# Performance work log

Measured on AMD Instinct MI355X. Metric: run time of the kernel, lower is better.

## Reference

```python
"""One layer of a bidirectional hybrid encoder trunk with parallel head groups.

x: (BATCH, SEQ, D_MODEL) float32 -> y: (BATCH, SEQ, D_MODEL).
  h = x + W_out [ FourierGroups(P_f) ; gMLPGroups(P_g) ],  P = RMSNorm(x) W_in
  h = h + W_down relu(RMSNorm(h) W_up)^2
  y = RMSNorm(h)
"""
import jax, jax.numpy as jnp
from jax import lax


D_MODEL = 2048
BATCH = 8
SEQ = 2048
DEPTH = 1

MIX_WIDTH = D_MODEL
GROUP_DIM = 128
FOURIER_WIDTH = MIX_WIDTH // 2
GMLP_WIDTH = MIX_WIDTH - FOURIER_WIDTH
N_FOURIER_GROUPS = FOURIER_WIDTH // GROUP_DIM
N_GMLP_HEADS = GMLP_WIDTH // GROUP_DIM
IN_PROJ_WIDTH = FOURIER_WIDTH + 2 * GMLP_WIDTH
CHUNK = 128
D_FF = 4 * D_MODEL
EPS = 1e-6


def rmsnorm(x, g):
    xf = x.astype(jnp.float32)
    y = xf * lax.rsqrt(jnp.mean(xf * xf, axis=-1, keepdims=True) + EPS)
    return (y * g.astype(jnp.float32)).astype(x.dtype)


def fourier_groups(a, w_f):
    B, S, _ = a.shape
    a4 = a.reshape(B, S, N_FOURIER_GROUPS, GROUP_DIM).astype(jnp.float32)
    f = jnp.real(jnp.fft.fft2(a4, axes=(1, 3), norm="ortho")).astype(a.dtype)
    y = jnp.einsum('bsgc,gcd->bsgd', f, w_f)
    return y.reshape(B, S, FOURIER_WIDTH)


def gmlp_groups(z, g_v, w_s, b_s):
    B, S, _ = z.shape
    z = jax.nn.gelu(z, approximate=False)
    u, v = z[..., :GMLP_WIDTH], z[..., GMLP_WIDTH:]
    v = rmsnorm(v.reshape(B, S, N_GMLP_HEADS, GROUP_DIM), g_v)
    v = v.reshape(B, S // CHUNK, CHUNK, N_GMLP_HEADS, GROUP_DIM)
    s = jnp.einsum('hpq,bnqhd->bnphd', w_s, v) + b_s.T[None, None, :, :, None]
    return u * s.reshape(B, S, GMLP_WIDTH)


def setup_inputs(seed: int = 0) -> dict:
    key = jax.random.key(seed)
    ks = jax.random.split(key, 14)
    f32 = jnp.float32
    x = jax.random.normal(ks[0], (BATCH, SEQ, D_MODEL), f32)
    norm_mix_g = 1.0 + 0.05 * jax.random.normal(ks[1], (D_MODEL,), f32)
    w_in = jax.random.normal(ks[2], (D_MODEL, IN_PROJ_WIDTH), f32) * D_MODEL ** -0.5
    fourier_w = jax.random.normal(ks[3], (N_FOURIER_GROUPS, GROUP_DIM, GROUP_DIM), f32) * GROUP_DIM ** -0.5
    gmlp_v_g = 1.0 + 0.05 * jax.random.normal(ks[4], (N_GMLP_HEADS, GROUP_DIM), f32)
    gmlp_ws = jax.random.normal(ks[5], (N_GMLP_HEADS, CHUNK, CHUNK), f32) * CHUNK ** -0.5
    gmlp_b = 1.0 + 0.01 * jax.random.normal(ks[6], (N_GMLP_HEADS, CHUNK), f32)
    w_out = jax.random.normal(ks[7], (MIX_WIDTH, D_MODEL), f32) * MIX_WIDTH ** -0.5
    norm_mlp_g = 1.0 + 0.05 * jax.random.normal(ks[8], (D_MODEL,), f32)
    w_up = jax.random.normal(ks[9], (D_MODEL, D_FF), f32) * D_MODEL ** -0.5
    w_down = jax.random.normal(ks[10], (D_FF, D_MODEL), f32) * D_FF ** -0.5
    norm_final_g = 1.0 + 0.05 * jax.random.normal(ks[11], (D_MODEL,), f32)
    return {"x": x, "norm_mix_g": norm_mix_g, "w_in": w_in, "fourier_w": fourier_w,
            "gmlp_v_g": gmlp_v_g, "gmlp_ws": gmlp_ws, "gmlp_b": gmlp_b, "w_out": w_out,
            "norm_mlp_g": norm_mlp_g, "w_up": w_up, "w_down": w_down,
            "norm_final_g": norm_final_g}


def reference(x, norm_mix_g, w_in, fourier_w, gmlp_v_g, gmlp_ws, gmlp_b, w_out,
              norm_mlp_g, w_up, w_down, norm_final_g):
    h = x
    for _ in range(DEPTH):
        p = jnp.einsum('bsd,de->bse', rmsnorm(h, norm_mix_g), w_in)
        y_f = fourier_groups(p[..., :FOURIER_WIDTH], fourier_w)
        y_g = gmlp_groups(p[..., FOURIER_WIDTH:], gmlp_v_g, gmlp_ws, gmlp_b)
        mix = jnp.concatenate([y_f, y_g], axis=-1)
        h = h + jnp.einsum('bse,ed->bsd', mix, w_out)
        a = jnp.einsum('bsd,df->bsf', rmsnorm(h, norm_mlp_g), w_up)
        h = h + jnp.einsum('bsf,fd->bsd', jnp.square(jax.nn.relu(a)), w_down)
    return rmsnorm(h, norm_final_g)
```

## Files before the change

kernel.hip:

```cpp
#include <hip/hip_runtime.h>
#include <hip/hip_cooperative_groups.h>
#include <cstdio>
#include <cstdint>
namespace cg = cooperative_groups;

#define LAS __attribute__((address_space(3)))
#define GAS __attribute__((address_space(1)))
typedef unsigned short bf16_t;
typedef short bf16x8 __attribute__((ext_vector_type(8)));
typedef float f32x4 __attribute__((ext_vector_type(4)));
typedef float f32x2 __attribute__((ext_vector_type(2)));
typedef unsigned u32x4 __attribute__((ext_vector_type(4)));

constexpr int DM = 2048, SEQ = 2048, NB = 8, MT = NB * SEQ;
constexpr int FW = 1024, NIN = 3072, DFF = 8192;
constexpr float EPS = 1e-6f;

constexpr size_t MiB = 1u << 20;
constexpr size_t WS_RSX = 0, WS_SSH = 64 * 1024, WS_SSH2 = 128 * 1024;
constexpr size_t WS_BAR = 256 * 1024;
constexpr size_t WS_PCNT = 320 * 1024;
constexpr size_t WS_IGMIX = 384 * 1024, WS_IGMLP = 400 * 1024;
constexpr size_t WS_YA = 576 * 1024;
constexpr size_t WS_Y1024 = 512 * 1024;
constexpr size_t WS_GT = 1 * MiB;
constexpr size_t WS_WIN = 2 * MiB;
constexpr size_t WS_WOUT = 14 * MiB;
constexpr size_t WS_WUP = 22 * MiB;
constexpr size_t WS_WDN = 54 * MiB;
constexpr size_t WS_DFT = 86 * MiB;
constexpr size_t WS_XG = 102 * MiB;
constexpr size_t WS_PF = 166 * MiB;
constexpr size_t WS_U = 198 * MiB;
constexpr size_t WS_VT = 230 * MiB;
constexpr size_t WS_B12 = 262 * MiB;
constexpr size_t WS_MIX = 326 * MiB;
constexpr size_t WS_ACT = 166 * MiB;
constexpr size_t WS_END = 422 * MiB;

constexpr int BM = 256, BK = 64, HALF = 128, HTB = HALF * BK * 2, STAGE_BYTES = 8 * HTB, NXCD = 8, WGM = 8;
constexpr int LDS_BYTES = 147456;

__host__ __device__ __forceinline__ int lds_byte(int r, int c) { const int st = (r >> 4) * 2 + (c >> 5), rr = r & 15, cc = c & 31, ob = rr * 64 + cc * 2; return st * 1024 + (ob ^ (((ob >> 9) & 1) << 5)); }
__host__ __device__ __forceinline__ void stage_rc(int b, int& R, int& C) { const int st = b / 1024, sb = b % 1024, swz = sb ^ (((sb >> 9) & 1) << 5); R = (st >> 1) * 16 + swz / 64; C = (st & 1) * 32 + (swz % 64) / 2; }
__host__ __device__ __forceinline__ int perm32(int rho) { const int n = rho >> 4, i = rho & 15; return 8 * (i >> 2) + 4 * n + (i & 3); }

struct Unit { int pm, pn, ty; };
struct Gemm { int lda, ldb, K; int ksA = BK * 2, ksB = BK * 2; };

struct StaticOrder {
    int nM, nN, nwg, G, c;
    __device__ void init(int M, int N, int G_, int c_) { nM = M / BM; nN = N / BM; nwg = nM * nN; G = G_; c = c_; }
    __device__ bool next(int i, Unit& u) const {
        const long L = (long)i * G + c; if (L >= nwg) return false;
        int wgid = (int)L; { const int q = nwg / NXCD, r = nwg % NXCD, xcd = wgid % NXCD, off = wgid / NXCD; wgid = (xcd < r ? xcd * (q + 1) : r * (q + 1) + (xcd - r) * q) + off; }
        const int nig = WGM * nN, gid = wgid / nig, fm = gid * WGM, gsz = (nM - fm) < WGM ? (nM - fm) : WGM;
        u.pm = fm + ((wgid % nig) % gsz); u.pn = (wgid % nig) / gsz; u.ty = 0; return true;
    }
};

__device__ __forceinline__ unsigned cvt_pk_bf16(float lo, float hi) { unsigned r; asm volatile("v_cvt_pk_bf16_f32 %0, %1, %2" : "=v"(r) : "v"(lo), "v"(hi)); return r; }
__device__ __forceinline__ float bf2f(unsigned short b) { return __builtin_bit_cast(float, ((unsigned)b) << 16); }
__device__ __forceinline__ f32x2 gelu_pk(f32x2 v) {
    const f32x2 av = __builtin_elementwise_abs(v), d = av * 0.2316418882f + 1.0f;
    f32x2 t; t.x = __builtin_amdgcn_rcpf(d.x); t.y = __builtin_amdgcn_rcpf(d.y);
    f32x2 q = t * 0.5307027145f + (-0.7265760135f); q = q * t + 0.7107068705f; q = q * t + (-0.142248368f); q = q * t + 0.127414796f; q = q * t;
    const f32x2 s = (v * v) * (-0.72134752044f);
    f32x2 e; e.x = __builtin_amdgcn_exp2f(s.x); e.y = __builtin_amdgcn_exp2f(s.y);
    const f32x2 m = v * (q * e), r = v - m;
    f32x2 o; o.x = v.x < 0.f ? m.x : r.x; o.y = v.y < 0.f ? m.y : r.y; return o;
}
__device__ __forceinline__ f32x4 gelu4(f32x4 v) { f32x2 a = gelu_pk((f32x2){v[0], v[1]}), b = gelu_pk((f32x2){v[2], v[3]}); return (f32x4){a.x, a.y, b.x, b.y}; }
__device__ __forceinline__ u32x4 pack8(f32x4 v0, f32x4 v1) { u32x4 w; w.x = cvt_pk_bf16(v0[0], v0[1]); w.y = cvt_pk_bf16(v0[2], v0[3]); w.z = cvt_pk_bf16(v1[0], v1[1]); w.w = cvt_pk_bf16(v1[2], v1[3]); return w; }

__device__ __forceinline__ int lane_id() { int l; asm volatile("v_mbcnt_lo_u32_b32 %0, -1, 0\n\tv_mbcnt_hi_u32_b32 %0, -1, %0" : "=v"(l)); return l; }
#define XB_TMO      128
#define XB_XCNT(j)  (256  + 64 * (j))
#define XB_XSUB(j)  (1280 + 64 * (j))
#define XB_XGEN(j)  (2304 + 64 * (j))
#define XB_TOP      3328
#define XB_TOPGEN   3392
#define XCD_BAR_WORDS 3456
#define XB_SPIN_CAP (1u << 20)
__device__ __forceinline__ unsigned xb_ld(unsigned* p)              { return __hip_atomic_load(p, __ATOMIC_RELAXED, __HIP_MEMORY_SCOPE_AGENT); }
__device__ __forceinline__ unsigned xb_add(unsigned* p, unsigned v) { return __hip_atomic_fetch_add(p, v, __ATOMIC_RELAXED, __HIP_MEMORY_SCOPE_AGENT); }
__device__ __forceinline__ unsigned xb_xcc_id() { return (unsigned)__builtin_amdgcn_s_getreg((3 << 11) | 20) & 0xFu; }
#define XB_SPIN(cond, bar) do { unsigned _sp = 0; while (cond) { __builtin_amdgcn_s_sleep(1); \
    if ((++_sp & 255u) == 0u) { if (xb_ld(&(bar)[XB_TMO])) break; if (_sp > XB_SPIN_CAP) { atomicAdd(&(bar)[XB_TMO], 1u); break; } } } } while (0)
__device__ __forceinline__ void xcd_barrier_complete(unsigned* bar, unsigned x, unsigned G, unsigned& nloc, unsigned& nx) {
    unsigned sum, cnt, mine, sp = 0u;
    for (;;) {
        sum = 0u; cnt = 0u; mine = 0u;
#pragma unroll
        for (unsigned j = 0; j < 16; ++j) { const unsigned c = xb_ld(&bar[XB_XCNT(j)]); sum += c; cnt += (c > 0u) ? 1u : 0u; mine = (j == x) ? c : mine; }
        if (sum == G) break;
        __builtin_amdgcn_s_sleep(1);
        if ((++sp & 255u) == 0u) { if (xb_ld(&bar[XB_TMO])) break; if (sp > XB_SPIN_CAP) { atomicAdd(&bar[XB_TMO], 1u); break; } }
    }
    nloc = mine > 0u ? mine : 1u; nx = cnt > 0u ? cnt : 1u;
}
__device__ __forceinline__ void xcd_barrier(unsigned* bar, unsigned x, volatile LAS unsigned* st, unsigned G, int tid) {
    asm volatile("s_waitcnt vmcnt(0)" ::: "memory");
    __syncthreads();
    if (tid == 0) {
        __builtin_amdgcn_s_waitcnt(0);
        unsigned nloc = st[0], nx = st[1];
        if (nloc == 0u) { xcd_barrier_complete(bar, x, G, nloc, nx); st[0] = nloc; st[1] = nx; }
        const unsigned old = xb_add(&bar[XB_XSUB(x)], 1u);
        const unsigned gen = old / nloc;
        if (old + 1u == (gen + 1u) * nloc) {
            __builtin_amdgcn_fence(__ATOMIC_RELEASE, "agent");
            asm volatile("s_waitcnt vmcnt(0)" ::: "memory");
            const unsigned og = xb_add(&bar[XB_TOP], 1u);
            const unsigned tg = og / nx;
            if (og + 1u == (tg + 1u) * nx) xb_add(&bar[XB_TOPGEN], 1u);
            else XB_SPIN(xb_ld(&bar[XB_TOPGEN]) == tg, bar);
            __builtin_amdgcn_fence(__ATOMIC_ACQUIRE, "agent");
            xb_add(&bar[XB_XGEN(x)], 1u);
            asm volatile("s_waitcnt vmcnt(0)" ::: "memory");
        } else {
            XB_SPIN(xb_ld(&bar[XB_XGEN(x)]) == gen, bar);
            __builtin_amdgcn_fence(__ATOMIC_ACQUIRE, "agent");
            asm volatile("s_waitcnt vmcnt(0)" ::: "memory");
        }
    }
    __syncthreads();
}

struct SchedStd {
    StaticOrder so; const char* A; const char* B; size_t ta, tb;
    __device__ __forceinline__ bool next(int i, Unit& u) const { return so.next(i, u); }
    __device__ __forceinline__ void ptrs(const Unit& u, const char*& a, const char*& b) const { a = A + (size_t)u.pm * ta; b = B + (size_t)u.pn * tb; }
};
struct SchedIn {
    int c; const char* XG; const char* W;
    __device__ __forceinline__ bool next(int i, Unit& u) const { if (i >= 3) return false; const int x = c & 7, j = c >> 3, jj = j & 7, ct = j >> 3; u.pn = ct;
        if (jj < 4) { u.pm = 8 * x + jj + (i == 1 ? 4 : 0); u.ty = i == 0 ? 0 : (i == 1 ? 3 : 1); }
        else        { u.pm = 8 * x + jj - (i == 2 ? 4 : 0); u.ty = i == 0 ? 1 : 2; }
        return true; }
    __device__ __forceinline__ void ptrs(const Unit& u, const char*& a, const char*& b) const {
        const int wt = (u.ty == 1 ? 4 : (u.ty == 2 ? 8 : 0)) + u.pn;
        const char* xa = XG + (size_t)u.pm * (size_t)(256 * DM * 2); const char* wb = W + (size_t)wt * (size_t)(256 * DM * 2);
        if (u.ty == 1) { a = xa; b = wb; } else { a = wb; b = xa; }
    }
};
typedef f32x4 Acc[2][2][4][2];

struct EpiIn {
    static constexpr bool PERM = true;
    bf16_t* AT; bf16_t* U; bf16_t* VT; const float* rstd; float* ya;
    __device__ __forceinline__ void operator()(const Acc& acc, const Unit& u, int wr, int wc, int fr_, int fq_) const {
        int fr = fr_, fq = fq_; asm volatile("" : "+v"(fr), "+v"(fq));
        if (u.ty == 1) {
            const int row0 = u.pm * BM + wr * 64 + fr, col0 = u.pn * BM + wc * 32 + 8 * fq;
#pragma unroll
            for (int ai = 0; ai < 2; ++ai)
#pragma unroll
                for (int m = 0; m < 4; ++m) { const int r = row0 + ai * HALF + m * 16; const float rs = rstd[r]; bf16_t* rowp = U + (size_t)r * FW + col0;
#pragma unroll
                    for (int bj = 0; bj < 2; ++bj) { f32x4 v0 = gelu4(acc[ai][bj][m][0] * rs), v1 = gelu4(acc[ai][bj][m][1] * rs);
                        *(u32x4*)(rowp + bj * HALF) = pack8(v0, v1); } }
        } else {
            const int col0 = u.pm * BM + wc * 32 + 8 * fq;
            f32x4 rs[2][2];
#pragma unroll
            for (int bj = 0; bj < 2; ++bj)
#pragma unroll
                for (int n = 0; n < 2; ++n) rs[bj][n] = *(const f32x4*)(rstd + col0 + bj * HALF + 4 * n);
            if (u.ty == 2) {
#pragma unroll
                for (int ai = 0; ai < 2; ++ai)
#pragma unroll
                    for (int m = 0; m < 4; ++m) { const int hh = u.pn * 2 + ai, dd = wr * 64 + m * 16 + fr;
                        const int r5 = dd & 31, frag = (((wc * 4 + (dd >> 5)) * 2 + ((r5 >> 2) & 1)) * 64 + fq * 16 + (r5 >> 3) * 4 + (r5 & 3)) * 8;
#pragma unroll
                        for (int bj = 0; bj < 2; ++bj) { f32x4 v0 = gelu4(acc[ai][bj][m][0] * rs[bj][0]), v1 = gelu4(acc[ai][bj][m][1] * rs[bj][1]);
                            *(u32x4*)(VT + (size_t)((u.pm * 2 + bj) * 8 + hh) * 16384 + frag) = pack8(v0, v1); } }
            } else {
                const int b = u.pm >> 3, s0 = (u.pm & 7) * BM + wc * 32 + 8 * fq;
#pragma unroll
                for (int ai = 0; ai < 2; ++ai) {
                    u32x4 pw[4][2];
                    if (u.ty == 3) {
#pragma unroll
                        for (int m = 0; m < 4; ++m)
#pragma unroll
                            for (int bj = 0; bj < 2; ++bj) pw[m][bj] = *(const u32x4*)(AT + (size_t)((b * 8 + u.pn * 2 + ai) * 128 + wr * 64 + m * 16 + fr) * SEQ + s0 - 1024 + bj * HALF);
                        asm volatile("" ::: "memory");
                    }
#pragma unroll
                    for (int m = 0; m < 4; ++m) { const int n = (b * 8 + u.pn * 2 + ai) * 128 + wr * 64 + m * 16 + fr; bf16_t* rowp = AT + (size_t)n * SEQ + s0; float t = 0.f;
#pragma unroll
                        for (int bj = 0; bj < 2; ++bj) { const f32x4 a0 = acc[ai][bj][m][0] * rs[bj][0], a1 = acc[ai][bj][m][1] * rs[bj][1];
                            t += ((a0[0] - a0[1]) + (a0[2] - a0[3])) + ((a1[0] - a1[1]) + (a1[2] - a1[3]));
                            if (u.ty == 0) *(u32x4*)(rowp + bj * HALF) = pack8(a0, a1);
                            else { f32x4 p0, p1;
                                p0[0] = __builtin_bit_cast(float, pw[m][bj].x << 16); p0[1] = __builtin_bit_cast(float, pw[m][bj].x & 0xffff0000u); p0[2] = __builtin_bit_cast(float, pw[m][bj].y << 16); p0[3] = __builtin_bit_cast(float, pw[m][bj].y & 0xffff0000u);
                                p1[0] = __builtin_bit_cast(float, pw[m][bj].z << 16); p1[1] = __builtin_bit_cast(float, pw[m][bj].z & 0xffff0000u); p1[2] = __builtin_bit_cast(float, pw[m][bj].w << 16); p1[3] = __builtin_bit_cast(float, pw[m][bj].w & 0xffff0000u);
                                *(u32x4*)(rowp - 1024 + bj * HALF) = pack8(p0 + a0, p1 + a1);
                                *(u32x4*)(rowp + bj * HALF) = pack8(p0 - a0, p1 - a1); } }
                        t += __shfl_xor(t, 16); t += __shfl_xor(t, 32);
                        if (fq == 0) unsafeAtomicAdd(ya + n, t); }
                    asm volatile("" ::: "memory");
                }
            }
        }
    }
};
struct SchedPair {
    int w, NW; const char* D; const char* B;
    __device__ __forceinline__ bool next(int i, Unit& u) const { const int pi = w + (i >> 1) * NW; if (pi >= 128) return false; const int x = pi & 7, j = pi >> 3; u.pm = j & 3; u.pn = x * 4 + (j >> 2); u.ty = i & 1; return true; }
    __device__ __forceinline__ void ptrs(const Unit& u, const char*& a, const char*& b) const { a = D + (size_t)u.pm * (256 * 2048 * 2) + u.ty * 2048; b = B + (size_t)u.pn * (256 * 2048 * 2) + (u.pm >> 1) * 2048; }
};
struct EpiDftZ {
    static constexpr bool PERM = true;
    bf16_t* Z;
    __device__ __forceinline__ void operator()(const Acc& acc, const Unit& u, int wr, int wc, int fr_, int fq_) const {
        int fr = fr_, fq = fq_; asm volatile("" : "+v"(fr), "+v"(fq));
        bf16_t* zb = Z + (size_t)(u.pn * 4 + u.pm) * (2 * 256 * 256) + u.ty * 128 + wc * 32 + 8 * fq;
#pragma unroll
        for (int ai = 0; ai < 2; ++ai)
#pragma unroll
            for (int m = 0; m < 4; ++m) { const int r = ai * HALF + wr * 64 + m * 16 + fr;
#pragma unroll
                for (int bj = 0; bj < 2; ++bj) *(u32x4*)(zb + (size_t)(bj * 256 + r) * 256) = pack8(acc[ai][bj][m][0], acc[ai][bj][m][1]); }
    }
};
struct SchedPost {
    int w, NW; const char* Z; const char* GP;
    __device__ __forceinline__ bool next(int i, Unit& u) const { const int pi = w + (i >> 1) * NW; if (pi >= 128) return false; const int x = pi & 7, j = pi >> 3; u.pm = j & 3; u.pn = x * 4 + (j >> 2); u.ty = i & 1; return true; }
    __device__ __forceinline__ void ptrs(const Unit& u, const char*& a, const char*& b) const { a = Z + (size_t)((u.pn * 4 + u.pm) * 2 + u.ty) * (256 * 256 * 2); b = GP + (size_t)((u.pn & 3) * 2 + u.ty) * (256 * 256 * 2); }
};
struct EpiPost {
    static constexpr bool PERM = true;
    bf16_t* MIX;
    __device__ __forceinline__ void operator()(const Acc& acc, const Unit& u, int wr, int wc, int fr_, int fq_) const {
        int fr = fr_, fq = fq_; asm volatile("" : "+v"(fr), "+v"(fq));
        const int b = u.pn >> 2, col0 = ((u.pn & 3) * 2 + u.ty) * 128 + wc * 32 + 8 * fq;
#pragma unroll
        for (int ai = 0; ai < 2; ++ai)
#pragma unroll
            for (int m = 0; m < 4; ++m) { const int rr = (u.pm & 1) * BM + ai * HALF + wr * 64 + m * 16 + fr, k = 2 * rr + (u.pm >> 1);
                *(u32x4*)(MIX + (size_t)(b * SEQ + k) * DM + col0) = pack8(acc[ai][0][m][0], acc[ai][0][m][1]);
                if (k != 0) *(u32x4*)(MIX + (size_t)(b * SEQ + SEQ - k) * DM + col0) = pack8(acc[ai][1][m][0], acc[ai][1][m][1]); }
    }
};
struct EpiOut {
    static constexpr bool PERM = true;
    bf16_t* XGH; const float* igmix; const float* gmlp; float* ss;
    __device__ __forceinline__ void operator()(const Acc& acc, const Unit& u, int wr, int wc, int fr, int fq) const {
        const int row0 = u.pm * BM + wr * 64 + fr, col0 = u.pn * BM + wc * 32 + 8 * fq;
#pragma unroll
        for (int ai = 0; ai < 2; ++ai)
#pragma unroll
            for (int m = 0; m < 4; ++m) { const int r = row0 + ai * HALF + m * 16; const size_t o = (size_t)r * DM + col0; float s = 0.f;
#pragma unroll
                for (int bj = 0; bj < 2; ++bj) {
                    const u32x4 xw = *(const u32x4*)(XGH + o + bj * HALF);
                    const f32x4 i0 = *(const f32x4*)(igmix + col0 + bj * HALF), i1 = *(const f32x4*)(igmix + col0 + bj * HALF + 4), g0 = *(const f32x4*)(gmlp + col0 + bj * HALF), g1 = *(const f32x4*)(gmlp + col0 + bj * HALF + 4);
                    f32x4 x0, x1;
                    x0[0] = __builtin_bit_cast(float, xw.x << 16); x0[1] = __builtin_bit_cast(float, xw.x & 0xffff0000u); x0[2] = __builtin_bit_cast(float, xw.y << 16); x0[3] = __builtin_bit_cast(float, xw.y & 0xffff0000u);
                    x1[0] = __builtin_bit_cast(float, xw.z << 16); x1[1] = __builtin_bit_cast(float, xw.z & 0xffff0000u); x1[2] = __builtin_bit_cast(float, xw.w << 16); x1[3] = __builtin_bit_cast(float, xw.w & 0xffff0000u);
                    const f32x4 h0 = acc[ai][bj][m][0] + x0 * i0, h1 = acc[ai][bj][m][1] + x1 * i1;
                    s += (h0[0] * h0[0] + h0[1] * h0[1]) + (h0[2] * h0[2] + h0[3] * h0[3]) + (h1[0] * h1[0] + h1[1] * h1[1]) + (h1[2] * h1[2] + h1[3] * h1[3]);
                    *(u32x4*)(XGH + o + bj * HALF) = pack8(h0 * g0, h1 * g1);
                }
                s += __shfl_xor(s, 16); s += __shfl_xor(s, 32);
                if (fq == 0) unsafeAtomicAdd(ss + r, s);
            }
    }
};
struct EpiUp {
    static constexpr bool PERM = true;
    bf16_t* ACT;
    __device__ __forceinline__ void operator()(const Acc& acc, const Unit& u, int wr, int wc, int fr, int fq) const {
#pragma unroll
        for (int ai = 0; ai < 2; ++ai)
#pragma unroll
            for (int m = 0; m < 4; ++m) { const int R = ai * HALF + wr * 64 + m * 16 + fr;
                bf16_t* rowp = ACT + ((size_t)(u.pm * 128 + u.pn * 4 + (wc >> 1)) * 256 + R) * 64 + (wc & 1) * 32 + 8 * fq;
#pragma unroll
                for (int bj = 0; bj < 2; ++bj) { f32x4 v0 = acc[ai][bj][m][0], v1 = acc[ai][bj][m][1];
#pragma unroll
                    for (int j = 0; j < 4; ++j) { v0[j] = fmaxf(v0[j], 0.f); v0[j] *= v0[j]; v1[j] = fmaxf(v1[j], 0.f); v1[j] *= v1[j]; }
                    *(u32x4*)(rowp + bj * (2 * 256 * 64)) = pack8(v0, v1); } }
    }
};

struct EpiDown {
    static constexpr bool PERM = true;
    bf16_t* HGH; const float* igmlp; const float* ssin; float* ss;
    __device__ __forceinline__ void operator()(const Acc& acc, const Unit& u, int wr, int wc, int fr, int fq) const {
        const int row0 = u.pm * BM + wr * 64 + fr, col0 = u.pn * BM + wc * 32 + 8 * fq;
#pragma unroll
        for (int ai = 0; ai < 2; ++ai)
#pragma unroll
            for (int m = 0; m < 4; ++m) { const int r = row0 + ai * HALF + m * 16; const size_t o = (size_t)r * DM + col0; float s = 0.f;
                const float rs2 = __builtin_amdgcn_rcpf(ssin[r] * (1.0f / DM) + EPS);
#pragma unroll
                for (int bj = 0; bj < 2; ++bj) {
                    const u32x4 xw = *(const u32x4*)(HGH + o + bj * HALF);
                    const f32x4 i0 = *(const f32x4*)(igmlp + col0 + bj * HALF), i1 = *(const f32x4*)(igmlp + col0 + bj * HALF + 4);
                    f32x4 x0, x1;
                    x0[0] = __builtin_bit_cast(float, xw.x << 16); x0[1] = __builtin_bit_cast(float, xw.x & 0xffff0000u); x0[2] = __builtin_bit_cast(float, xw.y << 16); x0[3] = __builtin_bit_cast(float, xw.y & 0xffff0000u);
                    x1[0] = __builtin_bit_cast(float, xw.z << 16); x1[1] = __builtin_bit_cast(float, xw.z & 0xffff0000u); x1[2] = __builtin_bit_cast(float, xw.w << 16); x1[3] = __builtin_bit_cast(float, xw.w & 0xffff0000u);
                    const f32x4 h0 = acc[ai][bj][m][0] * rs2 + x0 * i0, h1 = acc[ai][bj][m][1] * rs2 + x1 * i1;
                    s += (h0[0] * h0[0] + h0[1] * h0[1]) + (h0[2] * h0[2] + h0[3] * h0[3]) + (h1[0] * h1[0] + h1[1] * h1[1]) + (h1[2] * h1[2] + h1[3] * h1[3]);
                    *(u32x4*)(HGH + o + bj * HALF) = pack8(h0, h1);
                }
                s += __shfl_xor(s, 16); s += __shfl_xor(s, 32);
                if (fq == 0) unsafeAtomicAdd(ss + r, s);
            }
    }
};

struct SchedFinal {
    int c; const char* A; const char* B;
    __device__ __forceinline__ bool next(int i, Unit& u) const { if (i >= 2) return false; const int x = c & 7, j = c >> 3; u.pm = i * 32 + x * 4 + (j >> 3); u.pn = j & 7; u.ty = 0; return true; }
    __device__ __forceinline__ void ptrs(const Unit& u, const char*& a, const char*& b) const { a = A + (size_t)u.pm * ((size_t)256 * DFF * 2); b = B + (size_t)u.pn * ((size_t)256 * DFF * 2); }
};
struct EpiFinal {
    static constexpr bool PERM = true;
    const bf16_t* HGH; const float* igmlp; const float* ssin; float* ss; unsigned* pcnt; const float* gfin; float* out;
    __device__ __forceinline__ void operator()(Acc& acc, const Unit& u, int wr, int wc, int fr_, int fq_) const {
        int fr = fr_, fq = fq_; asm volatile("" : "+v"(fr), "+v"(fq));
        const int row0 = u.pm * BM + wr * 64 + fr, col0 = u.pn * BM + wc * 32 + 8 * fq;
#pragma unroll
        for (int ai = 0; ai < 2; ++ai)
#pragma unroll
            for (int m = 0; m < 4; ++m) { const int r = row0 + ai * HALF + m * 16; const size_t o = (size_t)r * DM + col0; float s = 0.f;
                const float rs2 = __builtin_amdgcn_rcpf(ssin[r] * (1.0f / DM) + EPS);
#pragma unroll
                for (int bj = 0; bj < 2; ++bj) {
                    const u32x4 xw = *(const u32x4*)(HGH + o + bj * HALF);
                    const f32x4 i0 = *(const f32x4*)(igmlp + col0 + bj * HALF), i1 = *(const f32x4*)(igmlp + col0 + bj * HALF + 4);
                    f32x4 x0, x1;
                    x0[0] = __builtin_bit_cast(float, xw.x << 16); x0[1] = __builtin_bit_cast(float, xw.x & 0xffff0000u); x0[2] = __builtin_bit_cast(float, xw.y << 16); x0[3] = __builtin_bit_cast(float, xw.y & 0xffff0000u);
                    x1[0] = __builtin_bit_cast(float, xw.z << 16); x1[1] = __builtin_bit_cast(float, xw.z & 0xffff0000u); x1[2] = __builtin_bit_cast(float, xw.w << 16); x1[3] = __builtin_bit_cast(float, xw.w & 0xffff0000u);
                    const f32x4 h0 = acc[ai][bj][m][0] * rs2 + x0 * i0, h1 = acc[ai][bj][m][1] * rs2 + x1 * i1;
                    s += (h0[0] * h0[0] + h0[1] * h0[1]) + (h0[2] * h0[2] + h0[3] * h0[3]) + (h1[0] * h1[0] + h1[1] * h1[1]) + (h1[2] * h1[2] + h1[3] * h1[3]);
                    acc[ai][bj][m][0] = h0; acc[ai][bj][m][1] = h1;
                }
                s += __shfl_xor(s, 16); s += __shfl_xor(s, 32);
                if (fq == 0) unsafeAtomicAdd(ss + r, s);
            }
        asm volatile("s_waitcnt vmcnt(0)" ::: "memory");
        unsigned* pc = pcnt + 64 * u.pm;
        if (fr == 0 && fq == 0) __hip_atomic_fetch_add(pc, 1u, __ATOMIC_RELAXED, __HIP_MEMORY_SCOPE_AGENT);
        { unsigned sp = 0; while ((unsigned)__builtin_amdgcn_readfirstlane((int)__hip_atomic_load(pc, __ATOMIC_RELAXED, __HIP_MEMORY_SCOPE_AGENT)) < 64u) { __builtin_amdgcn_s_sleep(1); if (++sp > (1u << 20)) break; } }
#pragma unroll
        for (int ai = 0; ai < 2; ++ai)
#pragma unroll
            for (int m = 0; m < 4; ++m) { const int r = row0 + ai * HALF + m * 16; const size_t o = (size_t)r * DM + col0;
                const float rs = 1.0f / sqrtf(__hip_atomic_load(ss + r, __ATOMIC_RELAXED, __HIP_MEMORY_SCOPE_AGENT) * (1.0f / DM) + EPS);
#pragma unroll
                for (int bj = 0; bj < 2; ++bj) {
                    const f32x4 g0 = *(const f32x4*)(gfin + col0 + bj * HALF), g1 = *(const f32x4*)(gfin + col0 + bj * HALF + 4);
// ... 112 lines not shown
#undef PG8_STAGE
#undef PG8_LDA
#undef PG8_LDB
#undef PG8_MMA
#undef PG8_WAIT_V
#undef PG8_WAIT_L
#undef PG8_BAR
#undef PG8_SCHED
}

#define LDS_WAIT() asm volatile("s_waitcnt lgkmcnt(0)" ::: "memory")
__device__ __forceinline__ float wave_sum(float v) {
#pragma unroll
    for (int o = 1; o < 64; o <<= 1) v += __shfl_xor(v, o);
    return v;
}
__device__ __forceinline__ void tr_load(f32x4 (&v)[16], const float* W, int N, int item, int lane) {
    const int nblk = N >> 6, kb = item / nblk, nb = item - kb * nblk, k0 = kb << 6, n0 = nb << 6, lr = lane >> 4, lc = lane & 15;
    const float* src = W + (size_t)k0 * N + n0 + 4 * lc;
#pragma unroll
    for (int i = 0; i < 16; ++i) { const int kk = 8 * (i >> 1) + 2 * lr + (i & 1); v[i] = __builtin_nontemporal_load((const f32x4*)(src + (size_t)kk * N)); }
}
__device__ __forceinline__ void tr_store(const f32x4 (&v)[16], int K, int N, bf16_t* WT, LAS unsigned char* scr, int item, int lane_) {
    int lane = lane_; asm volatile("" : "+v"(lane));
    const int nblk = N >> 6, kb = item / nblk, nb = item - kb * nblk, k0 = kb << 6, n0 = nb << 6, lr = lane >> 4, lc = lane & 15;
#pragma unroll
    for (int ip = 0; ip < 8; ++ip)
#pragma unroll
        for (int e = 0; e < 4; ++e) *(LAS unsigned*)(scr + (4 * lc + e) * 128 + ((ip ^ (lc & 7)) << 4) + 4 * lr) = cvt_pk_bf16(v[2 * ip][e], v[2 * ip + 1][e]);
    LDS_WAIT(); asm volatile("" ::: "memory");
    const int c = lane & 7;
#pragma unroll
    for (int j = 0; j < 8; ++j) { const int n = (lane >> 3) + 8 * j;
        const u32x4 o = *(const LAS u32x4*)(scr + n * 128 + ((c ^ ((n >> 2) & 7)) << 4));
        *(u32x4*)(WT + (size_t)(n0 + n) * K + k0 + 8 * c) = o; }
    LDS_WAIT(); asm volatile("" ::: "memory");
}
__device__ __forceinline__ void p0_transpose_item(const float* W, int K, int N, bf16_t* WT, LAS unsigned char* scr, int item, int lane) {
    f32x4 v[16]; tr_load(v, W, N, item, lane); tr_store(v, K, N, WT, scr, item, lane);
}

struct Args { const float* in[12]; float* out; unsigned char* ws; };

__global__ void __launch_bounds__(512, 2) fwd_megakernel(Args args) {
    extern __shared__ __attribute__((aligned(16))) unsigned char lds_raw[];
    LAS unsigned char* lds = (LAS unsigned char*)lds_raw;
    cg::grid_group grid = cg::this_grid();
    const int tid = threadIdx.x, lane = tid & 63, wave = __builtin_amdgcn_readfirstlane(tid >> 6);
    const int G = gridDim.x, bx = blockIdx.x;
    unsigned char* ws = args.ws;
    const float* x = args.in[0]; const float* g_mix = args.in[1]; const float* w_in = args.in[2]; const float* w_f = args.in[3];
    const float* g_v = args.in[4]; const float* w_s = args.in[5]; const float* b_s = args.in[6]; const float* w_out = args.in[7];
    const float* g_mlp = args.in[8]; const float* w_up = args.in[9]; const float* w_dn = args.in[10]; const float* g_fin = args.in[11];
    float* out = args.out;
    unsigned* gbar = (unsigned*)(ws + WS_BAR); unsigned* pcnt = (unsigned*)(ws + WS_PCNT); float* ya = (float*)(ws + WS_YA); float* igmix = (float*)(ws + WS_IGMIX); float* igmlp = (float*)(ws + WS_IGMLP);
    float* rstd_x = (float*)(ws + WS_RSX); float* ss_h = (float*)(ws + WS_SSH); float* ss_h2 = (float*)(ws + WS_SSH2);
    bf16_t* GT = (bf16_t*)(ws + WS_GT); bf16_t* WIN = (bf16_t*)(ws + WS_WIN); bf16_t* WOUT = (bf16_t*)(ws + WS_WOUT);
    bf16_t* WUP = (bf16_t*)(ws + WS_WUP); bf16_t* WDN = (bf16_t*)(ws + WS_WDN); bf16_t* DFT = (bf16_t*)(ws + WS_DFT);
    bf16_t* XG = (bf16_t*)(ws + WS_XG); bf16_t* PF = (bf16_t*)(ws + WS_PF); bf16_t* U = (bf16_t*)(ws + WS_U); bf16_t* VT = (bf16_t*)(ws + WS_VT);
    bf16_t* B12 = (bf16_t*)(ws + WS_B12); bf16_t* MIX = (bf16_t*)(ws + WS_MIX); bf16_t* ACT = (bf16_t*)(ws + WS_ACT);

    volatile LAS unsigned* xst = (volatile LAS unsigned*)(lds + 131072 + 1024);
    if (tid == 0) { xst[0] = 0u; xst[1] = 0u; }
    const unsigned xcc = xb_xcc_id();
    for (int i = bx * 512 + tid; i < XCD_BAR_WORDS; i += G * 512) gbar[i] = 0u;
    grid.sync();
    if (tid == 0) (void)xb_add(&gbar[XB_XCNT(xcc)], 1u);
    {
        const int gw = bx * 8 + wave, NGW = G * 8, gt = bx * 512 + tid, NGT = G * 512;
        for (int i = gt; i < MT; i += NGT) { ss_h[i] = 0.f; ss_h2[i] = 0.f; if (i < NB * FW) ya[i] = 0.f; if (i < DM) { igmix[i] = 1.0f / g_mix[i]; igmlp[i] = 1.0f / g_mlp[i]; } if (i < 64 * 64) pcnt[i] = 0u; }
        for (int vb = bx; vb < 256; vb += G) {
            const int g = vb >> 5, sub = vb & 31;
            LAS float* wl = (LAS float*)lds;
#pragma unroll
            for (int i = 0; i < 8; ++i) ((LAS f32x4*)wl)[tid + 512 * i] = ((const f32x4*)(w_f + (size_t)g * 16384))[tid + 512 * i];
            __syncthreads();
            const int d = tid & 127, p = sub * 8 + (tid >> 7) * 2, cs = p >> 7, c = p & 127;
            float a0 = 0.f, a1 = 0.f;
#pragma unroll 8
            for (int j = 0; j < 128; ++j) { const float w = wl[j * 128 + d];
                const float p0 = (float)((c * j) & 127) * (1.0f / 128.0f), p1 = (float)(((c + 1) * j) & 127) * (1.0f / 128.0f);
                const float t0 = cs ? -__builtin_amdgcn_sinf(p0) : __builtin_amdgcn_cosf(p0), t1 = cs ? -__builtin_amdgcn_sinf(p1) : __builtin_amdgcn_cosf(p1);
                a0 += t0 * w; a1 += t1 * w; }
            { const float v0 = a0 * (1.0f / 512.0f), v1 = a1 * (1.0f / 512.0f);
              *(unsigned*)(GT + (size_t)g * 65536 + (size_t)d * 256 + cs * 128 + c) = cvt_pk_bf16(v0, v1);
              *(unsigned*)(GT + (size_t)g * 65536 + (size_t)(128 + d) * 256 + cs * 128 + c) = cs ? cvt_pk_bf16(-v0, -v1) : cvt_pk_bf16(v0, v1); }
            __syncthreads();
        }
        LAS unsigned char* scr = lds + wave * 16384;
        constexpr int I_IN = (DM / 64) * (NIN / 64), I_OUT = (DM / 64) * (DM / 64);
        for (int it = gw; it < I_IN + I_OUT; it += NGW) { if (it < I_IN) p0_transpose_item(w_in, DM, NIN, WIN, scr, it, lane); else p0_transpose_item(w_out, DM, DM, WOUT, scr, it - I_IN, lane); }
        for (int m = 2 * gw; m < MT; m += 2 * NGW) {
            const f32x4* xr = (const f32x4*)(x + (size_t)m * DM) + lane; const f32x4* gr = (const f32x4*)g_mix + lane;
            f32x4 v[2][8]; float s0 = 0.f, s1 = 0.f;
#pragma unroll
            for (int j = 0; j < 8; ++j) { v[0][j] = __builtin_nontemporal_load(xr + 64 * j); v[1][j] = __builtin_nontemporal_load(xr + 512 + 64 * j); }
#pragma unroll
            for (int j = 0; j < 8; ++j) { s0 += (v[0][j][0] * v[0][j][0] + v[0][j][1] * v[0][j][1]) + (v[0][j][2] * v[0][j][2] + v[0][j][3] * v[0][j][3]);
                                          s1 += (v[1][j][0] * v[1][j][0] + v[1][j][1] * v[1][j][1]) + (v[1][j][2] * v[1][j][2] + v[1][j][3] * v[1][j][3]); }
            s0 = wave_sum(s0); s1 = wave_sum(s1);
            if (lane == 0) { rstd_x[m] = 1.0f / sqrtf(s0 * (1.0f / DM) + EPS); rstd_x[m + 1] = 1.0f / sqrtf(s1 * (1.0f / DM) + EPS); }
            unsigned long long* o8 = (unsigned long long*)(XG + (size_t)m * DM) + lane;
#pragma unroll
            for (int j = 0; j < 8; ++j) { const f32x4 gg = gr[64 * j]; const f32x4 t0 = v[0][j] * gg, t1 = v[1][j] * gg;
                o8[64 * j] = (unsigned long long)cvt_pk_bf16(t0[0], t0[1]) | ((unsigned long long)cvt_pk_bf16(t0[2], t0[3]) << 32);
                o8[512 + 64 * j] = (unsigned long long)cvt_pk_bf16(t1[0], t1[1]) | ((unsigned long long)cvt_pk_bf16(t1[2], t1[3]) << 32); }
        }
        for (int q = gt; q < 1024 * 256; q += NGT) {
            const int r = q >> 8, col0 = (q & 255) * 8, cs = col0 >> 10, s0 = col0 & 1023, k = r < 512 ? 2 * r : 2 * (r - 512) + 1;
            float v[8];
#pragma unroll
            for (int j = 0; j < 8; ++j) { const float ph = (float)((k * (s0 + j)) & 2047) * (1.0f / 2048.0f); v[j] = cs ? __builtin_amdgcn_sinf(ph) : __builtin_amdgcn_cosf(ph); }
            u32x4 o; o.x = cvt_pk_bf16(v[0], v[1]); o.y = cvt_pk_bf16(v[2], v[3]); o.z = cvt_pk_bf16(v[4], v[5]); o.w = cvt_pk_bf16(v[6], v[7]);
            *(u32x4*)(DFT + (size_t)r * 2048 + col0) = o;
        }
    }
    xcd_barrier(gbar, xcc, xst, (unsigned)G, wave * 64 + lane_id());

    {
        Gemm g{DM, DM, DM}; SchedIn S{bx, (const char*)XG, (const char*)WIN};
        EpiIn E{B12, U, VT, rstd_x, ya};
        gemm_phase<EpiIn, SchedIn, true, true>(lds, g, S, E, wave);
    }
    xcd_barrier(gbar, xcc, xst, (unsigned)G, wave * 64 + lane_id());

    {
        const int NW = G >> 1;
        if (bx < NW) {
            { Gemm g{2048, 2048, SEQ / 2}; SchedPair S{bx, NW, (const char*)DFT, (const char*)B12};
              EpiDftZ E{PF};
              gemm_phase<EpiDftZ, SchedPair, true, true>(lds, g, S, E, wave); }
            { Gemm g{256, 256, 256}; SchedPost S{bx, NW, (const char*)PF, (const char*)GT};
              EpiPost E{MIX};
              gemm_phase<EpiPost, SchedPost, true, true>(lds, g, S, E, wave); }
            {
                const int ww = bx * 8 + wave, NWW = NW * 8, ln = lane_id(); LAS unsigned char* scr = lds + wave * 16384;
                constexpr int I_DN = (DFF / 64) * (DM / 64);
                for (int it = ww; it < I_DN; it += 2 * NWW) { const int it2 = it + NWW; const bool two = it2 < I_DN;
                    f32x4 va[16], vb[16];
                    tr_load(va, w_dn, DM, it, ln); if (two) tr_load(vb, w_dn, DM, it2, ln);
                    tr_store(va, DFF, DM, WDN, scr, it, ln); if (two) tr_store(vb, DFF, DM, WDN, scr, it2, ln); }
            }
        } else {
            const int hw = (bx - NW) * 8 + wave, NHW = (G - NW) * 8, ln = lane_id();
            for (int n = hw; n < NB * FW; n += NHW) {
                const int d = n & 127, g = (n >> 7) & 7; const unsigned gw2 = *(const unsigned*)(GT + (size_t)g * 65536 + (size_t)d * 256 + 2 * ln);
                const float y0 = ya[(n & ~127) + 2 * ln], y1 = ya[(n & ~127) + 2 * ln + 1];
                float t = __builtin_bit_cast(float, gw2 << 16) * y0 + __builtin_bit_cast(float, gw2 & 0xffff0000u) * y1;
                t = wave_sum(t);
                if (ln == 0) MIX[(size_t)((n >> 10) * SEQ + SEQ / 2) * DM + (n & 1023)] = (bf16_t)(cvt_pk_bf16(t, 0.f) & 0xffffu);
            }
    {
        const int w4 = wave & 3, sub = wave >> 2;
        bf16x8 bfr[2][4][2];
        if (bx - NW < 512) { const int u0 = (bx - NW) * 2 + sub; const unsigned l16 = (unsigned)lane_id() * 16u;
            const bf16_t* v0 = VT + (size_t)((((u0 >> 7) * 16 + ((u0 >> 3) & 15)) * 8 + (u0 & 7)) * 128) * 128;
#pragma unroll
            for (int ks = 0; ks < 2; ++ks)
#pragma unroll
                for (int gp = 0; gp < 4; ++gp)
#pragma unroll
                    for (int nn = 0; nn < 2; ++nn) bfr[ks][gp][nn] = *(const bf16x8*)((const char*)v0 + ((ks * 4 + gp) * 2 + nn) * 1024 + l16); }
        for (int it = bx - NW; it < 512; it += G - NW) {
            const int ln = lane_id(), fr = ln & 15, fq = ln >> 4; const unsigned lo16 = (unsigned)ln * 16u;
            const int unit = it * 2 + sub, h = unit & 7, n = (unit >> 3) & 15, b = unit >> 7, tok0 = b * SEQ + n * 128;
            const bf16_t* vt = VT + (size_t)(((b * 16 + n) * 8 + h) * 128) * 128;
            const float* wsh = w_s + (size_t)h * 128 * 128;
            f32x4 acc[2][4][2];
#pragma unroll
            for (int mi = 0; mi < 2; ++mi)
#pragma unroll
                for (int gp = 0; gp < 4; ++gp)
#pragma unroll
                    for (int nn = 0; nn < 2; ++nn) acc[mi][gp][nn] = (f32x4){0.f, 0.f, 0.f, 0.f};
            bf16x8 u8[2][4];
#pragma unroll
            for (int ks = 0; ks < 4; ++ks) {
                f32x4 wv[2][2];
#pragma unroll
                for (int mi = 0; mi < 2; ++mi) { const float* wp = wsh + (32 * w4 + 16 * mi + fr) * 128 + ks * 32 + fq * 8; wv[mi][0] = *(const f32x4*)wp; wv[mi][1] = *(const f32x4*)(wp + 4); }
                float ss[8];
#pragma unroll
                for (int j = 0; j < 8; ++j) ss[j] = 0.f;
#pragma unroll
                for (int gp = 0; gp < 4; ++gp)
#pragma unroll
                    for (int nn = 0; nn < 2; ++nn)
#pragma unroll
                        for (int j = 0; j < 8; ++j) { const float v = bf2f((unsigned short)bfr[ks & 1][gp][nn][j]); ss[j] += v * v; }
#pragma unroll
                for (int j = 0; j < 8; ++j) { float sv = ss[j];
                    sv += __builtin_bit_cast(float, __builtin_amdgcn_update_dpp(0, __builtin_bit_cast(int, sv), 0x128, 0xf, 0xf, false));
                    sv += __builtin_bit_cast(float, __builtin_amdgcn_update_dpp(0, __builtin_bit_cast(int, sv), 0x124, 0xf, 0xf, false));
                    sv += __builtin_bit_cast(float, __builtin_amdgcn_update_dpp(0, __builtin_bit_cast(int, sv), 0x122, 0xf, 0xf, false));
                    sv += __builtin_bit_cast(float, __builtin_amdgcn_update_dpp(0, __builtin_bit_cast(int, sv), 0x121, 0xf, 0xf, false));
                    ss[j] = __builtin_amdgcn_rsqf(sv * (1.0f / 128.0f) + EPS); }
                bf16x8 afr[2];
#pragma unroll
                for (int mi = 0; mi < 2; ++mi) { const f32x4 w0 = wv[mi][0], w1 = wv[mi][1];
                    u32x4 pk; pk.x = cvt_pk_bf16(w0[0] * ss[0], w0[1] * ss[1]); pk.y = cvt_pk_bf16(w0[2] * ss[2], w0[3] * ss[3]); pk.z = cvt_pk_bf16(w1[0] * ss[4], w1[1] * ss[5]); pk.w = cvt_pk_bf16(w1[2] * ss[6], w1[3] * ss[7]);
                    afr[mi] = __builtin_bit_cast(bf16x8, pk); }
#pragma unroll
                for (int mi = 0; mi < 2; ++mi)
#pragma unroll
                    for (int gp = 0; gp < 4; ++gp)
#pragma unroll
                        for (int nn = 0; nn < 2; ++nn) acc[mi][gp][nn] = __builtin_amdgcn_mfma_f32_16x16x32_bf16(bfr[ks & 1][gp][nn], afr[mi], acc[mi][gp][nn], 0, 0, 0);
                if (ks < 2) {
                    asm volatile("" ::: "memory");
#pragma unroll
                    for (int gp = 0; gp < 4; ++gp)
#pragma unroll
                        for (int nn = 0; nn < 2; ++nn) bfr[ks][gp][nn] = *(const bf16x8*)((const char*)vt + (((ks + 2) * 4 + gp) * 2 + nn) * 1024 + lo16);
                }
            }
            asm volatile("" ::: "memory");
#pragma unroll
            for (int mi = 0; mi < 2; ++mi)
#pragma unroll
                for (int gp = 0; gp < 4; ++gp) u8[mi][gp] = *(const bf16x8*)(U + (size_t)(tok0 + 32 * w4 + 16 * mi + fr) * FW + h * 128 + 32 * gp + 8 * fq);
            { const int itn = it + (G - NW);
              if (itn < 512) { const int un = itn * 2 + sub; const bf16_t* vn = VT + (size_t)((((un >> 7) * 16 + ((un >> 3) & 15)) * 8 + (un & 7)) * 128) * 128;
#pragma unroll
                for (int ks = 0; ks < 2; ++ks)
#pragma unroll
                    for (int gp = 0; gp < 4; ++gp)
#pragma unroll
                        for (int nn = 0; nn < 2; ++nn) bfr[ks][gp][nn] = *(const bf16x8*)((const char*)vn + ((ks * 4 + gp) * 2 + nn) * 1024 + lo16); } }
#pragma unroll
            for (int mi = 0; mi < 2; ++mi) { const int p = 32 * w4 + 16 * mi + fr, tok = tok0 + p; const float bias = b_s[h * 128 + p];
#pragma unroll
                for (int gp = 0; gp < 4; ++gp) { const int d0 = 32 * gp + 8 * fq;
                    const f32x4 gv0 = *(const f32x4*)(g_v + h * 128 + d0), gv1 = *(const f32x4*)(g_v + h * 128 + d0 + 4);
                    f32x4 y0, y1;
#pragma unroll
                    for (int j = 0; j < 4; ++j) { y0[j] = bf2f((unsigned short)u8[mi][gp][j]) * (acc[mi][gp][0][j] * gv0[j] + bias); y1[j] = bf2f((unsigned short)u8[mi][gp][4 + j]) * (acc[mi][gp][1][j] * gv1[j] + bias); }
                    *(u32x4*)(MIX + (size_t)tok * DM + FW + h * 128 + d0) = pack8(y0, y1); } }
        }
    }
            LAS unsigned char* scr = lds + wave * 16384;
            constexpr int I_UP = (DM / 64) * (DFF / 64);
            for (int it = hw; it < I_UP; it += 2 * NHW) {
                const int it2 = it + NHW; const bool two = it2 < I_UP;
                f32x4 va[16], vb[16];
                tr_load(va, w_up, DFF, it, ln); if (two) tr_load(vb, w_up, DFF, it2, ln);
                tr_store(va, DM, DFF, WUP, scr, it, ln); if (two) tr_store(vb, DM, DFF, WUP, scr, it2, ln);
            }
        }
    }
    xcd_barrier(gbar, xcc, xst, (unsigned)G, wave * 64 + lane_id());

    {
        Gemm g{DM, DM, DM}; SchedStd S; S.so.init(MT, DM, G, bx); S.A = (const char*)MIX; S.B = (const char*)WOUT; S.ta = (size_t)256 * DM * 2; S.tb = (size_t)256 * DM * 2;
        EpiOut E{XG, igmix, g_mlp, ss_h};
        gemm_phase<EpiOut, SchedStd, true, true>(lds, g, S, E, wave);
    }
    xcd_barrier(gbar, xcc, xst, (unsigned)G, wave * 64 + lane_id());

    {
        Gemm g{DM, DM, DM}; SchedStd S; S.so.init(MT, DFF, G, bx); S.A = (const char*)XG; S.B = (const char*)WUP; S.ta = (size_t)256 * DM * 2; S.tb = (size_t)256 * DM * 2;
        EpiUp E{ACT};
        gemm_phase<EpiUp, SchedStd, true, true>(lds, g, S, E, wave);
    }
    xcd_barrier(gbar, xcc, xst, (unsigned)G, wave * 64 + lane_id());

    if (G == 256) {
        Gemm g{64, DFF, DFF, 256 * 64 * 2, BK * 2}; SchedFinal S{bx, (const char*)ACT, (const char*)WDN};
        EpiFinal E{XG, igmlp, ss_h, ss_h2, pcnt, g_fin, out};
        gemm_phase<EpiFinal, SchedFinal, true, true>(lds, g, S, E, wave);
    } else {
    {
        Gemm g{64, DFF, DFF, 256 * 64 * 2, BK * 2}; SchedStd S; S.so.init(MT, DM, G, bx); S.A = (const char*)ACT; S.B = (const char*)WDN; S.ta = (size_t)256 * DFF * 2; S.tb = (size_t)256 * DFF * 2;
        EpiDown E{XG, igmlp, ss_h, ss_h2};
        gemm_phase<EpiDown, SchedStd, true, true>(lds, g, S, E, wave);
    }
    xcd_barrier(gbar, xcc, xst, (unsigned)G, wave * 64 + lane_id());

    {
        const int gw = bx * 8 + wave, NGW = G * 8, ln = lane_id();
        for (int m = 2 * gw; m < MT; m += 2 * NGW) {
            const u32x4* hrow = (const u32x4*)(XG + (size_t)m * DM) + ln; f32x4* orow = (f32x4*)(out + (size_t)m * DM) + 2 * ln; const f32x4* gr = (const f32x4*)g_fin + 2 * ln;
            u32x4 hv[2][4];
#pragma unroll
            for (int j = 0; j < 4; ++j) { hv[0][j] = hrow[64 * j]; hv[1][j] = hrow[256 + 64 * j]; }
            const float rs0 = 1.0f / sqrtf(ss_h2[m] * (1.0f / DM) + EPS), rs1 = 1.0f / sqrtf(ss_h2[m + 1] * (1.0f / DM) + EPS);
#pragma unroll
            for (int j = 0; j < 4; ++j) { const f32x4 g0 = gr[128 * j], g1 = gr[128 * j + 1];
#pragma unroll
                for (int rr = 0; rr < 2; ++rr) { const u32x4 h = hv[rr][j]; const float rs = rr ? rs1 : rs0; f32x4 v0, v1;
                    v0[0] = __builtin_bit_cast(float, h.x << 16); v0[1] = __builtin_bit_cast(float, h.x & 0xffff0000u); v0[2] = __builtin_bit_cast(float, h.y << 16); v0[3] = __builtin_bit_cast(float, h.y & 0xffff0000u);
                    v1[0] = __builtin_bit_cast(float, h.z << 16); v1[1] = __builtin_bit_cast(float, h.z & 0xffff0000u); v1[2] = __builtin_bit_cast(float, h.w << 16); v1[3] = __builtin_bit_cast(float, h.w & 0xffff0000u);
                    orow[rr * 512 + 128 * j] = v0 * rs * g0; orow[rr * 512 + 128 * j + 1] = v1 * rs * g1; } }
        }
    }
    }
}

extern "C" void kernel_launch(void* const* d_in, const int* in_sizes, int n_in, void* d_out, int out_size, void* d_ws, size_t ws_size, hipStream_t stream) {
    static int grid_blocks = 0;
    if (grid_blocks == 0) {
        if (n_in != 12 || in_sizes[0] != MT * DM || out_size != MT * DM || ws_size < WS_END) { fprintf(stderr, "kernel_launch: unexpected shapes (n_in %d, in0 %d, out %d, ws %zu)\n", n_in, n_in > 0 ? in_sizes[0] : -1, out_size, ws_size); grid_blocks = -1; return; }
        int dev = 0, cus = 0, per_cu = 0;
        hipGetDevice(&dev);
        hipDeviceGetAttribute(&cus, hipDeviceAttributeMultiprocessorCount, dev);
        if (hipFuncSetAttribute((const void*)fwd_megakernel, hipFuncAttributeMaxDynamicSharedMemorySize, LDS_BYTES) != hipSuccess) { fprintf(stderr, "kernel_launch: hipFuncSetAttribute failed\n"); grid_blocks = -1; return; }
        hipOccupancyMaxActiveBlocksPerMultiprocessor(&per_cu, (const void*)fwd_megakernel, 512, LDS_BYTES);
        if (per_cu < 1) { fprintf(stderr, "kernel_launch: occupancy query says %d blocks/CU\n", per_cu); per_cu = 1; }
        (void)hipGetLastError();
        grid_blocks = cus * per_cu;
        if (grid_blocks != 256) fprintf(stderr, "kernel_launch: the in-proj unit order assumes a 256-workgroup grid (got %d): output will be wrong\n", grid_blocks);
    }
    if (grid_blocks < 0) return;
    Args a{};
    for (int i = 0; i < 12; ++i) a.in[i] = (const float*)d_in[i];
    a.out = (float*)d_out; a.ws = (unsigned char*)d_ws;
    void* kargs[] = {&a};
    hipError_t e = hipLaunchCooperativeKernel((const void*)fwd_megakernel, dim3(grid_blocks), dim3(512), kargs, LDS_BYTES, stream);
    if (e != hipSuccess) fprintf(stderr, "cooperative launch failed: %s (grid %d)\n", hipGetErrorString(e), grid_blocks);
}
```

Measured before the change: 1.274 ms.

## Move U gelu to gMLP consumer and drop cross-iteration VT and pw prefetch

The gelu on the u half moves out of the in-projection GEMM epilogue and into the gMLP spatial-mix epilogue, where it is applied after loading U from memory. U is now stored pre-activation in bf16, which rounds before gelu and changes numerics slightly. The software prefetch of the next iteration's VT fragments is replaced by a load at the top of each iteration. The batched preload of the Fourier butterfly partner rows (pw) is replaced by a per-element load next to its use. Together these likely aim to cut register pressure and epilogue cost in the GEMM, at the cost of exposing load latency in the gMLP loop.

```diff
diff --git a/kernel.hip b/kernel.hip
--- a/kernel.hip
+++ b/kernel.hip
@@ -158,7 +158,7 @@
 #pragma unroll
                 for (int m = 0; m < 4; ++m) { const int r = row0 + ai * HALF + m * 16; const float rs = rstd[r]; bf16_t* rowp = U + (size_t)r * FW + col0;
 #pragma unroll
-                    for (int bj = 0; bj < 2; ++bj) { f32x4 v0 = gelu4(acc[ai][bj][m][0] * rs), v1 = gelu4(acc[ai][bj][m][1] * rs);
+                    for (int bj = 0; bj < 2; ++bj) { f32x4 v0 = acc[ai][bj][m][0] * rs, v1 = acc[ai][bj][m][1] * rs;
                         *(u32x4*)(rowp + bj * HALF) = pack8(v0, v1); } }
         } else {
             const int col0 = u.pm * BM + wc * 32 + 8 * fq;
@@ -179,30 +179,20 @@
             } else {
                 const int b = u.pm >> 3, s0 = (u.pm & 7) * BM + wc * 32 + 8 * fq;
 #pragma unroll
-                for (int ai = 0; ai < 2; ++ai) {
-                    u32x4 pw[4][2];
-                    if (u.ty == 3) {
-#pragma unroll
-                        for (int m = 0; m < 4; ++m)
-#pragma unroll
-                            for (int bj = 0; bj < 2; ++bj) pw[m][bj] = *(const u32x4*)(AT + (size_t)((b * 8 + u.pn * 2 + ai) * 128 + wr * 64 + m * 16 + fr) * SEQ + s0 - 1024 + bj * HALF);
-                        asm volatile("" ::: "memory");
-                    }
+                for (int ai = 0; ai < 2; ++ai)
 #pragma unroll
                     for (int m = 0; m < 4; ++m) { const int n = (b * 8 + u.pn * 2 + ai) * 128 + wr * 64 + m * 16 + fr; bf16_t* rowp = AT + (size_t)n * SEQ + s0; float t = 0.f;
 #pragma unroll
                         for (int bj = 0; bj < 2; ++bj) { const f32x4 a0 = acc[ai][bj][m][0] * rs[bj][0], a1 = acc[ai][bj][m][1] * rs[bj][1];
                             t += ((a0[0] - a0[1]) + (a0[2] - a0[3])) + ((a1[0] - a1[1]) + (a1[2] - a1[3]));
                             if (u.ty == 0) *(u32x4*)(rowp + bj * HALF) = pack8(a0, a1);
-                            else { f32x4 p0, p1;
-                                p0[0] = __builtin_bit_cast(float, pw[m][bj].x << 16); p0[1] = __builtin_bit_cast(float, pw[m][bj].x & 0xffff0000u); p0[2] = __builtin_bit_cast(float, pw[m][bj].y << 16); p0[3] = __builtin_bit_cast(float, pw[m][bj].y & 0xffff0000u);
-                                p1[0] = __builtin_bit_cast(float, pw[m][bj].z << 16); p1[1] = __builtin_bit_cast(float, pw[m][bj].z & 0xffff0000u); p1[2] = __builtin_bit_cast(float, pw[m][bj].w << 16); p1[3] = __builtin_bit_cast(float, pw[m][bj].w & 0xffff0000u);
+                            else { const u32x4 pw = *(const u32x4*)(rowp - 1024 + bj * HALF); f32x4 p0, p1;
+                                p0[0] = __builtin_bit_cast(float, pw.x << 16); p0[1] = __builtin_bit_cast(float, pw.x & 0xffff0000u); p0[2] = __builtin_bit_cast(float, pw.y << 16); p0[3] = __builtin_bit_cast(float, pw.y & 0xffff0000u);
+                                p1[0] = __builtin_bit_cast(float, pw.z << 16); p1[1] = __builtin_bit_cast(float, pw.z & 0xffff0000u); p1[2] = __builtin_bit_cast(float, pw.w << 16); p1[3] = __builtin_bit_cast(float, pw.w & 0xffff0000u);
                                 *(u32x4*)(rowp - 1024 + bj * HALF) = pack8(p0 + a0, p1 + a1);
                                 *(u32x4*)(rowp + bj * HALF) = pack8(p0 - a0, p1 - a1); } }
                         t += __shfl_xor(t, 16); t += __shfl_xor(t, 32);
                         if (fq == 0) unsafeAtomicAdd(ya + n, t); }
-                    asm volatile("" ::: "memory");
-                }
             }
         }
     }
@@ -621,20 +611,19 @@
             }
     {
         const int w4 = wave & 3, sub = wave >> 2;
-        bf16x8 bfr[2][4][2];
-        if (bx - NW < 512) { const int u0 = (bx - NW) * 2 + sub; const unsigned l16 = (unsigned)lane_id() * 16u;
-            const bf16_t* v0 = VT + (size_t)((((u0 >> 7) * 16 + ((u0 >> 3) & 15)) * 8 + (u0 & 7)) * 128) * 128;
-#pragma unroll
-            for (int ks = 0; ks < 2; ++ks)
-#pragma unroll
-                for (int gp = 0; gp < 4; ++gp)
-#pragma unroll
-                    for (int nn = 0; nn < 2; ++nn) bfr[ks][gp][nn] = *(const bf16x8*)((const char*)v0 + ((ks * 4 + gp) * 2 + nn) * 1024 + l16); }
         for (int it = bx - NW; it < 512; it += G - NW) {
             const int ln = lane_id(), fr = ln & 15, fq = ln >> 4; const unsigned lo16 = (unsigned)ln * 16u;
             const int unit = it * 2 + sub, h = unit & 7, n = (unit >> 3) & 15, b = unit >> 7, tok0 = b * SEQ + n * 128;
             const bf16_t* vt = VT + (size_t)(((b * 16 + n) * 8 + h) * 128) * 128;
             const float* wsh = w_s + (size_t)h * 128 * 128;
+            bf16x8 bfr[2][4][2];
+#pragma unroll
+            for (int ks = 0; ks < 2; ++ks) {
+#pragma unroll
+                for (int gp = 0; gp < 4; ++gp)
+#pragma unroll
+                    for (int nn = 0; nn < 2; ++nn) bfr[ks][gp][nn] = *(const bf16x8*)((const char*)vt + ((ks * 4 + gp) * 2 + nn) * 1024 + lo16);
+            }
             f32x4 acc[2][4][2];
 #pragma unroll
             for (int mi = 0; mi < 2; ++mi)
@@ -688,22 +677,18 @@
             for (int mi = 0; mi < 2; ++mi)
 #pragma unroll
                 for (int gp = 0; gp < 4; ++gp) u8[mi][gp] = *(const bf16x8*)(U + (size_t)(tok0 + 32 * w4 + 16 * mi + fr) * FW + h * 128 + 32 * gp + 8 * fq);
-            { const int itn = it + (G - NW);
-              if (itn < 512) { const int un = itn * 2 + sub; const bf16_t* vn = VT + (size_t)((((un >> 7) * 16 + ((un >> 3) & 15)) * 8 + (un & 7)) * 128) * 128;
-#pragma unroll
-                for (int ks = 0; ks < 2; ++ks)
-#pragma unroll
-                    for (int gp = 0; gp < 4; ++gp)
-#pragma unroll
-                        for (int nn = 0; nn < 2; ++nn) bfr[ks][gp][nn] = *(const bf16x8*)((const char*)vn + ((ks * 4 + gp) * 2 + nn) * 1024 + lo16); } }
 #pragma unroll
             for (int mi = 0; mi < 2; ++mi) { const int p = 32 * w4 + 16 * mi + fr, tok = tok0 + p; const float bias = b_s[h * 128 + p];
 #pragma unroll
                 for (int gp = 0; gp < 4; ++gp) { const int d0 = 32 * gp + 8 * fq;
                     const f32x4 gv0 = *(const f32x4*)(g_v + h * 128 + d0), gv1 = *(const f32x4*)(g_v + h * 128 + d0 + 4);
                     f32x4 y0, y1;
-#pragma unroll
-                    for (int j = 0; j < 4; ++j) { y0[j] = bf2f((unsigned short)u8[mi][gp][j]) * (acc[mi][gp][0][j] * gv0[j] + bias); y1[j] = bf2f((unsigned short)u8[mi][gp][4 + j]) * (acc[mi][gp][1][j] * gv1[j] + bias); }
+                    f32x4 ua, ub;
+#pragma unroll
+                    for (int j = 0; j < 4; ++j) { ua[j] = bf2f((unsigned short)u8[mi][gp][j]); ub[j] = bf2f((unsigned short)u8[mi][gp][4 + j]); }
+                    ua = gelu4(ua); ub = gelu4(ub);
+#pragma unroll
+                    for (int j = 0; j < 4; ++j) { y0[j] = ua[j] * (acc[mi][gp][0][j] * gv0[j] + bias); y1[j] = ub[j] * (acc[mi][gp][1][j] * gv1[j] + bias); }
                     *(u32x4*)(MIX + (size_t)tok * DM + FW + h * 128 + d0) = pack8(y0, y1); } }
         }
     }
```

New measurement: 1.265 ms. About the same (-0.7%).
